# Kernel tuning notes

Measured on AMD Instinct MI355X. Metric: run time of the kernel, lower is better.

## Reference

```python
"""Hybrid post-norm decoder layer with two parallel token mixers (DEPTH layers).

Per layer i (residual stream h of shape (BATCH, SEQ, D_MODEL)):
  z = h @ w_in[i]  -> columns split into [qA | kA | vA | qB | kB | vB | gate_A | gate_B]
  mixer A: MoBA block-sparse causal attention (16 heads x 128, rotary, blocks of 256,
           per-query top-3 fully-past blocks by q . mean(k_block) + own block causal,
           selected blocks gathered)
  mixer B: sliding-window (128) grouped-query attention, 32 q heads / 4 kv heads x 64,
           rotary, learned per-head attention sinks, banded blocks of 128 queries
  merge:   m = sigmoid(gate_A) * (yA @ w_up_a) + sigmoid(gate_B) * (yB @ w_up_b); mix = m @ w_o
  h = LayerNorm1(alpha * h + mix)                       (DeepNorm post-norm)
  h = LayerNorm2(alpha * h + relu(h @ w_ff_up)^2 @ w_ff_down)
  h = h + sigmoid(h @ w_ple_gate) * (p[i] @ w_ple)       (per-layer input embedding)
Inputs: x (BATCH, SEQ, D_MODEL), p (DEPTH, BATCH, SEQ, 256), per-layer weights stacked on a
leading DEPTH axis. Output: (BATCH, SEQ, D_MODEL).
"""
import jax, jax.numpy as jnp
from jax import lax
import numpy as np

D_MODEL = 4096
BATCH = 4
SEQ = 2048
DEPTH = 1

A_HEAD_DIM = 128
A_WIDTH = D_MODEL // 2
A_HEADS = A_WIDTH // A_HEAD_DIM
MOBA_BLOCK = 256
MOBA_TOPK = 3
MOBA_Q_CHUNK = 16
B_HEAD_DIM = 64
B_WIDTH = D_MODEL // 2
B_Q_HEADS = B_WIDTH // B_HEAD_DIM
B_GROUP = 8
B_KV_HEADS = B_Q_HEADS // B_GROUP
B_KV_WIDTH = B_KV_HEADS * B_HEAD_DIM
WINDOW = 128
D_FF = 4 * D_MODEL
PLE_DIM = 256
ROPE_THETA = 10000.0
LN_EPS = 1e-5
DEEPNORM_ALPHA = (2.0 * DEPTH) ** 0.25
DEEPNORM_BETA = (8.0 * DEPTH) ** -0.25
IN_SIZES = (A_WIDTH, A_WIDTH, A_WIDTH, B_WIDTH, B_KV_WIDTH, B_KV_WIDTH, D_MODEL, D_MODEL)
IN_SPLITS = tuple(int(s) for s in np.cumsum(IN_SIZES)[:-1])
IN_TOTAL = int(sum(IN_SIZES))


def rope(x, pos):
    half = x.shape[-1] // 2
    inv_freq = ROPE_THETA ** (-jnp.arange(half, dtype=jnp.float32) / half)
    ang = pos.astype(jnp.float32)[:, None] * inv_freq[None, :]
    cos = jnp.cos(ang).astype(x.dtype)
    sin = jnp.sin(ang).astype(x.dtype)
    x1, x2 = x[..., :half], x[..., half:]
    return jnp.concatenate([x1 * cos - x2 * sin, x1 * sin + x2 * cos], axis=-1)


def layer_norm(x, g, b):
    xf = x.astype(jnp.float32)
    mu = jnp.mean(xf, axis=-1, keepdims=True)
    var = jnp.mean(jnp.square(xf - mu), axis=-1, keepdims=True)
    y = (xf - mu) * lax.rsqrt(var + LN_EPS) * g.astype(jnp.float32) + b.astype(jnp.float32)
    return y.astype(x.dtype)


def moba_attention(q, k, v):
    bsz, n_heads, seq, hd = q.shape
    n_blocks = -(-seq // MOBA_BLOCK)
    pad = n_blocks * MOBA_BLOCK - seq
    k_blocks = jnp.pad(k, ((0, 0), (0, 0), (0, pad), (0, 0))).reshape(bsz, n_heads, n_blocks, MOBA_BLOCK, hd)
    v_blocks = jnp.pad(v, ((0, 0), (0, 0), (0, pad), (0, 0))).reshape(bsz, n_heads, n_blocks, MOBA_BLOCK, hd)
    k_mean = jnp.mean(k_blocks.astype(jnp.float32), axis=3)
    top_k = min(MOBA_TOPK, max(n_blocks - 1, 1))
    scale = hd ** -0.5
    b_idx = jnp.arange(bsz)[:, None, None]
    h_idx = jnp.arange(n_heads)[None, :, None]
    blk_ids = jnp.arange(n_blocks)
    key_offsets = jnp.arange(MOBA_BLOCK)

    def attend_chunk(c):
        q0 = c * MOBA_Q_CHUNK
        qc = lax.dynamic_slice_in_dim(q, q0, MOBA_Q_CHUNK, axis=2)
        blk = q0 // MOBA_BLOCK
        q_pos = q0 + jnp.arange(MOBA_Q_CHUNK)
        gate = jnp.einsum('bhqd,bhnd->bhqn', qc.astype(jnp.float32), k_mean)
        gate = jnp.where(blk_ids < blk, gate, -jnp.inf)
        _, sel = lax.top_k(gate, top_k)
        valid = sel < blk
        flat = sel.reshape(bsz, n_heads, MOBA_Q_CHUNK * top_k)
        k_sel = k_blocks[b_idx, h_idx, flat].reshape(bsz, n_heads, MOBA_Q_CHUNK, top_k, MOBA_BLOCK, hd)
        v_sel = v_blocks[b_idx, h_idx, flat].reshape(bsz, n_heads, MOBA_Q_CHUNK, top_k, MOBA_BLOCK, hd)
        s_sel = jnp.einsum('bhqd,bhqkjd->bhqkj', qc, k_sel, preferred_element_type=jnp.float32) * scale
        s_sel = jnp.where(valid[..., None], s_sel, -jnp.inf)
        k_own = lax.dynamic_index_in_dim(k_blocks, blk, axis=2, keepdims=False)
        v_own = lax.dynamic_index_in_dim(v_blocks, blk, axis=2, keepdims=False)
        s_own = jnp.einsum('bhqd,bhjd->bhqj', qc, k_own, preferred_element_type=jnp.float32) * scale
        k_pos = blk * MOBA_BLOCK + key_offsets
        s_own = jnp.where(k_pos[None, :] <= q_pos[:, None], s_own, -jnp.inf)
        s = jnp.concatenate([s_sel.reshape(bsz, n_heads, MOBA_Q_CHUNK, top_k * MOBA_BLOCK), s_own], axis=-1)
        prob = jax.nn.softmax(s, axis=-1)
        p_sel = prob[..., :top_k * MOBA_BLOCK].reshape(bsz, n_heads, MOBA_Q_CHUNK, top_k, MOBA_BLOCK).astype(v.dtype)
        p_own = prob[..., top_k * MOBA_BLOCK:].astype(v.dtype)
        return (jnp.einsum('bhqkj,bhqkjd->bhqd', p_sel, v_sel)
                + jnp.einsum('bhqj,bhjd->bhqd', p_own, v_own))

    out = lax.map(attend_chunk, jnp.arange(seq // MOBA_Q_CHUNK))
    return out.transpose(1, 2, 0, 3, 4).reshape(bsz, n_heads, seq, hd)


def swa_sink_attention(q, k, v, sinks):
    bsz, n_kv, grp, seq, hd = q.shape
    n_qb = seq // WINDOW
    qb = q.reshape(bsz, n_kv, grp, n_qb, WINDOW, hd)

    def band(t):
        tp = jnp.pad(t, ((0, 0), (0, 0), (WINDOW, 0), (0, 0)))
        prev = tp[:, :, :seq].reshape(bsz, n_kv, n_qb, WINDOW, hd)
        cur = tp[:, :, WINDOW:].reshape(bsz, n_kv, n_qb, WINDOW, hd)
        return jnp.concatenate([prev, cur], axis=3)

    k_band, v_band = band(k), band(v)
    s = jnp.einsum('bkgnqd,bknjd->bkgnqj', qb, k_band, preferred_element_type=jnp.float32) * (hd ** -0.5)
    n = jnp.arange(n_qb)[:, None, None]
    q_abs = n * WINDOW + jnp.arange(WINDOW)[None, :, None]
    k_abs = n * WINDOW + jnp.arange(2 * WINDOW)[None, None, :] - WINDOW
    mask = (k_abs >= 0) & (k_abs <= q_abs) & (q_abs - k_abs < WINDOW)
    s = jnp.where(mask, s, -jnp.inf)
    sink_col = jnp.broadcast_to(sinks.astype(jnp.float32)[None, :, :, None, None, None], s.shape[:-1] + (1,))
    prob = jax.nn.softmax(jnp.concatenate([s, sink_col], axis=-1), axis=-1)[..., :-1]
    out = jnp.einsum('bkgnqj,bknjd->bkgnqd', prob.astype(v.dtype), v_band)
    return out.reshape(bsz, n_kv, grp, seq, hd)


def setup_inputs(seed: int = 0) -> dict:
    key = jax.random.key(seed)
    ks = jax.random.split(key, 16)
    f32 = jnp.float32
    nrm = lambda k, shape, s: jax.random.normal(k, shape, f32) * s
    col_scale = jnp.concatenate([
        jnp.ones((2 * A_WIDTH,), f32), jnp.full((A_WIDTH,), DEEPNORM_BETA, f32),
        jnp.ones((B_WIDTH + B_KV_WIDTH,), f32), jnp.full((B_KV_WIDTH,), DEEPNORM_BETA, f32),
        jnp.ones((2 * D_MODEL,), f32)])
    return {
        'x': nrm(ks[0], (BATCH, SEQ, D_MODEL), 1.0),
        'p': nrm(ks[1], (DEPTH, BATCH, SEQ, PLE_DIM), 1.0),
        'w_in': nrm(ks[2], (DEPTH, D_MODEL, IN_TOTAL), D_MODEL ** -0.5) * col_scale,
        'b_gate': nrm(ks[3], (DEPTH, 2, D_MODEL), 0.02),
        'sinks': nrm(ks[4], (DEPTH, B_Q_HEADS), 0.5),
        'w_up_a': nrm(ks[5], (DEPTH, A_WIDTH, D_MODEL), DEEPNORM_BETA * A_WIDTH ** -0.5),
        'w_up_b': nrm(ks[6], (DEPTH, B_WIDTH, D_MODEL), DEEPNORM_BETA * B_WIDTH ** -0.5),
        'w_o': nrm(ks[7], (DEPTH, D_MODEL, D_MODEL), DEEPNORM_BETA * D_MODEL ** -0.5),
        'ln1_g': 1.0 + nrm(ks[8], (DEPTH, D_MODEL), 0.02),
        'ln1_b': nrm(ks[9], (DEPTH, D_MODEL), 0.02),
        'w_ff_up': nrm(ks[10], (DEPTH, D_MODEL, D_FF), D_MODEL ** -0.5),
        'w_ff_down': nrm(ks[11], (DEPTH, D_FF, D_MODEL), DEEPNORM_BETA * D_FF ** -0.5),
        'ln2_g': 1.0 + nrm(ks[12], (DEPTH, D_MODEL), 0.02),
        'ln2_b': nrm(ks[13], (DEPTH, D_MODEL), 0.02),
        'w_ple': nrm(ks[14], (DEPTH, PLE_DIM, D_MODEL), PLE_DIM ** -0.5),
        'w_ple_gate': nrm(ks[15], (DEPTH, D_MODEL, D_MODEL), D_MODEL ** -0.5),
    }


def reference(x, p, w_in, b_gate, sinks, w_up_a, w_up_b, w_o, ln1_g, ln1_b,
              w_ff_up, w_ff_down, ln2_g, ln2_b, w_ple, w_ple_gate):
    bsz, seq, _ = x.shape
    pos = jnp.arange(seq)
    h = x
    for i in range(DEPTH):
        z = jnp.einsum('bsd,df->bsf', h, w_in[i])
        qa, ka, va, qb, kb, vb, ga, gb = jnp.split(z, IN_SPLITS, axis=-1)
        to_heads_a = lambda t: t.reshape(bsz, seq, A_HEADS, A_HEAD_DIM).transpose(0, 2, 1, 3)
        qa_h, ka_h, va_h = rope(to_heads_a(qa), pos), rope(to_heads_a(ka), pos), to_heads_a(va)
        ya = moba_attention(qa_h, ka_h, va_h).transpose(0, 2, 1, 3).reshape(bsz, seq, A_WIDTH)
        qb_h = rope(qb.reshape(bsz, seq, B_KV_HEADS, B_GROUP, B_HEAD_DIM).transpose(0, 2, 3, 1, 4), pos)
        to_heads_b = lambda t: t.reshape(bsz, seq, B_KV_HEADS, B_HEAD_DIM).transpose(0, 2, 1, 3)
        kb_h, vb_h = rope(to_heads_b(kb), pos), to_heads_b(vb)
        yb = swa_sink_attention(qb_h, kb_h, vb_h, sinks[i].reshape(B_KV_HEADS, B_GROUP))
        yb = yb.transpose(0, 3, 1, 2, 4).reshape(bsz, seq, B_WIDTH)
        gate_a = jax.nn.sigmoid(ga + b_gate[i, 0])
        gate_b = jax.nn.sigmoid(gb + b_gate[i, 1])
        merged = (gate_a * jnp.einsum('bsc,cd->bsd', ya, w_up_a[i])
                  + gate_b * jnp.einsum('bsc,cd->bsd', yb, w_up_b[i]))
        mix = jnp.einsum('bsd,de->bse', merged, w_o[i])
        h = layer_norm(DEEPNORM_ALPHA * h + mix, ln1_g[i], ln1_b[i])
        u = jnp.square(jax.nn.relu(jnp.einsum('bsd,df->bsf', h, w_ff_up[i])))
        ff = jnp.einsum('bsf,fd->bsd', u, w_ff_down[i])
        h = layer_norm(DEEPNORM_ALPHA * h + ff, ln2_g[i], ln2_b[i])
        ple = jnp.einsum('bsp,pd->bsd', p[i], w_ple[i])
        h = h + jax.nn.sigmoid(jnp.einsum('bsd,de->bse', h, w_ple_gate[i])) * ple
    return h
```

## Files before the change

### kernel.hip

```cpp
#include <hip/hip_runtime.h>
#include <cstdio>
#include <cstdint>
#include <cmath>
namespace pg8 {
#define PG8_LAS __attribute__((address_space(3)))
typedef unsigned short bf16_t;
typedef short bf16x8 __attribute__((ext_vector_type(8)));
typedef float f32x4 __attribute__((ext_vector_type(4)));
typedef unsigned u32x4 __attribute__((ext_vector_type(4)));
constexpr int BM = 256, BK = 64, HALF = 128, HTB = HALF * BK * 2  , STAGE_BYTES = 8 * HTB, NXCD = 8, WGM = 8;

__host__ __device__ __forceinline__ int lds_byte(int r, int c) { const int st = (r >> 4) * 2 + (c >> 5), rr = r & 15, cc = c & 31, ob = rr * 64 + cc * 2; return st * 1024 + (ob ^ (((ob >> 9) & 1) << 5)); }
__host__ __device__ __forceinline__ void stage_rc(int b, int& R, int& C) { const int st = b / 1024, sb = b % 1024, swz = sb ^ (((sb >> 9) & 1) << 5); R = (st >> 1) * 16 + swz / 64; C = (st & 1) * 32 + (swz % 64) / 2; }
__host__ __device__ __forceinline__ int perm32(int rho) { const int n = rho >> 4, i = rho & 15; return 8 * (i >> 2) + 4 * n + (i & 3); }

struct Unit { int pm, pn; };
struct Gemm { const bf16_t* A; const bf16_t* Bt; int M, N, K; float oscale; };
typedef int i32x8 __attribute__((ext_vector_type(8)));
typedef int i32x4v __attribute__((ext_vector_type(4)));
__device__ __forceinline__ i32x8 cat16(bf16x8 lo, bf16x8 hi) { const i32x4v a = __builtin_bit_cast(i32x4v, lo), b = __builtin_bit_cast(i32x4v, hi); return __builtin_shufflevector(a, b, 0, 1, 2, 3, 4, 5, 6, 7); }

struct StaticOrder {
    int nM, nN, nwg, G, c;
    __host__ __device__ void init(int M, int N, int G_, int c_) { nM = M / BM; nN = N / BM; nwg = nM * nN; G = G_; c = c_; }
// ... 169 lines not shown
#undef PG8_SA
#undef PG8_SB
#undef PG8_STAGE
#undef PG8_LDA
#undef PG8_LDB
#undef PG8_MMA
#undef PG8_WAIT_V
#undef PG8_WAIT_L
#undef PG8_BAR
#undef PG8_SCHED
}
}

constexpr int NWAVES = 8;
constexpr int BATCH = 4, SEQ = 2048, DM = 4096, M = BATCH * SEQ;
constexpr int AW = 2048, AHEADS = 16, AD = 128;
constexpr int BQH = 32, BKVH = 4, BD = 64, BKVW = 256, WIN = 128;
constexpr int NIN = 16896, DFF = 16384, PLE = 256;
constexpr int MBLK = 256, NBLK = SEQ / MBLK, TOPK = 3;
constexpr float LN_EPS = 1e-5f;
constexpr float ALPHA = 1.189207115002721f;
constexpr float LOG2E = 1.4426950408889634f;
constexpr float QSCALE_A = 0.08838834764831845f * LOG2E;
constexpr float QSCALE_B = 0.125f * LOG2E;
constexpr int NPH = 10;

constexpr size_t MiB = 1u << 20;
constexpr size_t WS_CTL = 0, CTL_ZERO_BYTES = 832 * 1024;
constexpr size_t WS_TABA = 1 * MiB;
constexpr size_t WS_TABB = 2 * MiB;
constexpr size_t WS_KMP  = 3 * MiB;
constexpr size_t WS_WIN  = 4 * MiB;
constexpr size_t WS_TA   = WS_WIN;
constexpr size_t WS_WUPA = 136 * MiB, WS_WUPB = 152 * MiB, WS_WO = 168 * MiB, WS_WPLE = 200 * MiB, WS_WPLEG = 202 * MiB;
constexpr size_t WS_WFFUP = 234 * MiB;
constexpr size_t WS_PLE  = 72 * MiB;
constexpr size_t WS_WFFDN = 362 * MiB;
constexpr size_t WS_XB   = 490 * MiB;
constexpr size_t WS_H1B  = WS_XB;
constexpr size_t WS_PB   = 554 * MiB;
constexpr size_t WS_QA = 558 * MiB, WS_KA = 590 * MiB, WS_VA = 622 * MiB, WS_QB = 654 * MiB, WS_KB = 686 * MiB, WS_VB = 690 * MiB, WS_GA = 694 * MiB, WS_GB = 758 * MiB;
constexpr size_t WS_MG   = WS_QA;
constexpr size_t WS_U    = WS_QA;
constexpr size_t WS_YA = 822 * MiB, WS_YB = 854 * MiB;
constexpr size_t WS_H2B  = WS_YA;
constexpr size_t WS_END  = 886 * MiB;
constexpr int CW_BAR = 4096;
constexpr size_t CB_ST1 = 256 * 1024, CB_ST2 = 384 * 1024, CB_C1F = 512 * 1024, CB_C2F = 640 * 1024, CB_C1G = 768 * 1024, CB_C2G = 800 * 1024;
constexpr size_t WS_CF32 = 3 * MiB + 512 * 1024;
constexpr float FXS = 4294967296.0f;
__device__ __forceinline__ void fx_add(long long* p, float v) { atomicAdd((unsigned long long*)p, (unsigned long long)(long long)(v * FXS)); }

constexpr int RING_OFF = 0, RING_BYTES = 131072;
constexpr int LDSCTL_OFF = RING_BYTES, MISC_OFF = LDSCTL_OFF + 320;
constexpr int LDS_BYTES = 147456;

#define GAS __attribute__((address_space(1)))
#define LAS __attribute__((address_space(3)))
typedef unsigned short bf16;
typedef float f32x4 __attribute__((ext_vector_type(4)));
typedef float f32x2 __attribute__((ext_vector_type(2)));
typedef unsigned u32x4 __attribute__((ext_vector_type(4)));
typedef unsigned u32x2 __attribute__((ext_vector_type(2)));
typedef unsigned char f8;
constexpr float F8S_X = 4.f, F8S_WIN = 512.f, F8S_Y = 64.f, F8S_WUP = 512.f, F8S_MG = 64.f, F8S_WO = 512.f;
__device__ __forceinline__ unsigned pk4f8(float a, float b, float c, float d) {
    a = __builtin_amdgcn_fmed3f(a, -448.f, 448.f); b = __builtin_amdgcn_fmed3f(b, -448.f, 448.f); c = __builtin_amdgcn_fmed3f(c, -448.f, 448.f); d = __builtin_amdgcn_fmed3f(d, -448.f, 448.f);
    unsigned w = 0u; w = __builtin_amdgcn_cvt_pk_fp8_f32(a, b, w, false); w = __builtin_amdgcn_cvt_pk_fp8_f32(c, d, w, true); return w;
}
#define LDS_WAIT() asm volatile("s_waitcnt lgkmcnt(0)" ::: "memory")
#define VM_WAIT() asm volatile("s_waitcnt vmcnt(0)" ::: "memory")

typedef __bf16 bf16x2_t __attribute__((ext_vector_type(2)));
__device__ __forceinline__ unsigned pk2(float lo, float hi) { const f32x2 v = {lo, hi}; const bf16x2_t b = __builtin_convertvector(v, bf16x2_t); return __builtin_bit_cast(unsigned, b); }
__device__ __forceinline__ float bflo(unsigned u) { return __uint_as_float(u << 16); }
__device__ __forceinline__ float bfhi(unsigned u) { return __uint_as_float(u & 0xffff0000u); }
__device__ __forceinline__ float sigmoidf_(float x) { return __builtin_amdgcn_rcpf(1.0f + __expf(-x)); }
__device__ __forceinline__ float wave_sum(float v) {
#pragma unroll
    for (int o = 1; o < 64; o <<= 1) v += __shfl_xor(v, o);
    return v;
}
__device__ __forceinline__ float wave_max(float v) {
#pragma unroll
    for (int o = 1; o < 64; o <<= 1) v = fmaxf(v, __shfl_xor(v, o));
    return v;
}

#define XB_TMO      128
#define XB_XCNT(j)  (256  + 64 * (j))
#define XB_XSUB(j)  (1280 + 64 * (j))
#define XB_XGEN(j)  (2304 + 64 * (j))
#define XB_TOP      3328
#define XB_TOPGEN   3392
#define XCD_BAR_WORDS 3456
#define XB_SPIN_CAP (1u << 18)

__device__ __forceinline__ unsigned xb_ld(unsigned* p)              { return __hip_atomic_load(p, __ATOMIC_RELAXED, __HIP_MEMORY_SCOPE_AGENT); }
__device__ __forceinline__ unsigned xb_add(unsigned* p, unsigned v) { return __hip_atomic_fetch_add(p, v, __ATOMIC_RELAXED, __HIP_MEMORY_SCOPE_AGENT); }
__device__ __forceinline__ unsigned xb_xcc_id() { return (unsigned)__builtin_amdgcn_s_getreg((3 << 11) | 20) & 0xFu; }
#define XB_SPIN(cond, bar) do { unsigned _sp = 0; while (cond) { __builtin_amdgcn_s_sleep(1); \
    if ((++_sp & 255u) == 0u) { if (xb_ld(&(bar)[XB_TMO])) break; if (_sp > XB_SPIN_CAP) { atomicAdd(&(bar)[XB_TMO], 1u); break; } } } } while (0)

struct XcdBarrier {
    unsigned* bar; unsigned x;
    volatile LAS unsigned* st;
};
// ... 242 lines not shown
            for (int m = 0; m < 4; ++m) { const int row = row0 + ai * 128 + m * 16; const f32x2 sr = ln_stats(st, row);
#pragma unroll
                for (int bj = 0; bj < 2; ++bj)
#pragma unroll
                    for (int n = 0; n < 2; ++n) { const int co = col0 + bj * 128 + n * 16; const size_t off = (size_t)row * DM + co;
                        const f32x4 gg = *(const f32x4*)(g + co), bb = *(const f32x4*)(b + co), cc1 = *(const f32x4*)(c1 + co), cc2 = *(const f32x4*)(c2 + co);
                        const f32x4 h = (*(const f32x4*)(out + off) - sr[0]) * sr[1] * gg + bb, a = (acc[ai][bj][m][n] - cc1 * sr[0]) * sr[1] + cc2;
                        const u32x2 pw = *(const u32x2*)(PLEp + off); const f32x4 pl = {bflo(pw.x), bfhi(pw.x), bflo(pw.y), bfhi(pw.y)};
                        f32x4 o; o[0] = h[0] + sigmoidf_(a[0]) * pl[0]; o[1] = h[1] + sigmoidf_(a[1]) * pl[1]; o[2] = h[2] + sigmoidf_(a[2]) * pl[2]; o[3] = h[3] + sigmoidf_(a[3]) * pl[3];
                        *(f32x4*)(out + off) = o; }
                asm volatile("" ::: "memory"); }
    }
};

template <bool FOLD> __device__ __forceinline__ void p0_transpose_item(const float* W, int K, int N, bf16* WT, int kb, int nb, int mode, int lane, const float* gf = nullptr, const float* bfv = nullptr, long long* c1 = nullptr, long long* c2 = nullptr) {
    int lane_ = lane; asm volatile("" : "+v"(lane_));
    const int kg = lane_ & 7, nq = lane_ >> 3, k0 = 64 * kb + 8 * kg, ns = 32 * nb + 4 * nq;
    const float* src = W + (size_t)k0 * N + ns;
    f32x4 v[8];
#pragma unroll
    for (int j = 0; j < 8; ++j) v[j] = __builtin_nontemporal_load((const f32x4*)(src + (size_t)j * N));
    f32x4 a1 = {0.f, 0.f, 0.f, 0.f}, a2 = {0.f, 0.f, 0.f, 0.f};
    if (FOLD) {
#pragma unroll
        for (int j = 0; j < 8; ++j) { const float gk = gf[k0 + j], bk = bfv[k0 + j]; a2 += v[j] * bk; v[j] = v[j] * gk; } }
    int drow = ns, dstep = 1;
    if (mode != 0) { const int HW = (mode == 1) ? 128 : 64, half = HW >> 1, hbase = ns & ~(HW - 1), d = ns & (HW - 1), t = d >= half ? 1 : 0, i = d - half * t; drow = hbase + 2 * i + t; dstep = 2; }
#pragma unroll
    for (int c = 0; c < 4; ++c) { u32x4 o; o.x = pk2(v[0][c], v[1][c]); o.y = pk2(v[2][c], v[3][c]); o.z = pk2(v[4][c], v[5][c]); o.w = pk2(v[6][c], v[7][c]);
        if (FOLD) a1[c] = ((bflo(o.x) + bfhi(o.x)) + (bflo(o.y) + bfhi(o.y))) + ((bflo(o.z) + bfhi(o.z)) + (bflo(o.w) + bfhi(o.w)));
        __builtin_nontemporal_store(o, (u32x4*)(WT + (size_t)(drow + c * dstep) * K + k0)); }
    if (FOLD) {
#pragma unroll
        for (int o = 1; o < 8; o <<= 1) {
#pragma unroll
            for (int c = 0; c < 4; ++c) { a1[c] += __shfl_xor(a1[c], o); a2[c] += __shfl_xor(a2[c], o); } }
        if (kg == 0) {
#pragma unroll
            for (int c = 0; c < 4; ++c) { fx_add(c1 + ns + c, a1[c]); fx_add(c2 + ns + c, a2[c]); } }
    }
}
__device__ __forceinline__ void p0_transpose_item_f8(const float* W, int K, int N, f8* WT, int kb, int nb, int mode, float scale, int lane) {
    const int kg = lane & 7, nq = lane >> 3, k0 = 128 * kb + 16 * kg, ns = 32 * nb + 4 * nq;
    const float* src = W + (size_t)k0 * N + ns;
    f32x4 v[16];
#pragma unroll
    for (int j = 0; j < 16; ++j) v[j] = __builtin_nontemporal_load((const f32x4*)(src + (size_t)j * N)) * scale;
    int drow = ns, dstep = 1;
    if (mode != 0) { const int HW = (mode == 1) ? 128 : 64, half = HW >> 1, hbase = ns & ~(HW - 1), d = ns & (HW - 1), t = d >= half ? 1 : 0, i = d - half * t; drow = hbase + 2 * i + t; dstep = 2; }
#pragma unroll
    for (int c = 0; c < 4; ++c) { u32x4 o; o.x = pk4f8(v[0][c], v[1][c], v[2][c], v[3][c]); o.y = pk4f8(v[4][c], v[5][c], v[6][c], v[7][c]); o.z = pk4f8(v[8][c], v[9][c], v[10][c], v[11][c]); o.w = pk4f8(v[12][c], v[13][c], v[14][c], v[15][c]);
        __builtin_nontemporal_store(o, (u32x4*)(WT + (size_t)(drow + c * dstep) * K + k0)); }
}
__device__ __forceinline__ void sincos_acc(float a, float& s, float& c) {
    const double x = (double)a, kd = rint(x * 0.63661977236758134308);
    double r = fma(-kd, 1.57079632679489655800e+00, x); r = fma(-kd, 6.12323399573676603587e-17, r);
    const double r2 = r * r;
    const double sp = r * (1.0 + r2 * (-1.0 / 6 + r2 * (1.0 / 120 + r2 * (-1.0 / 5040 + r2 * (1.0 / 362880 + r2 * (-1.0 / 39916800 + r2 * (1.0 / 6227020800.0)))))));
    const double cp = 1.0 + r2 * (-0.5 + r2 * (1.0 / 24 + r2 * (-1.0 / 720 + r2 * (1.0 / 40320 + r2 * (-1.0 / 3628800 + r2 * (1.0 / 479001600 + r2 * (-1.0 / 87178291200.0)))))));
    const int q = (int)kd & 3;
    const double sv = (q == 0) ? sp : (q == 1) ? cp : (q == 2) ? -sp : -cp, cv = (q == 0) ? cp : (q == 1) ? -sp : (q == 2) ? -cp : sp;
    s = (float)sv; c = (float)cv;
}

typedef short bf16x8 __attribute__((ext_vector_type(8)));
typedef short s16x4 __attribute__((ext_vector_type(4)));
typedef float f32x16 __attribute__((ext_vector_type(16)));
#define MFMA32(a, b, c) __builtin_amdgcn_mfma_f32_32x32x16_bf16((a), (b), (c), 0, 0, 0)
__device__ __forceinline__ bf16x8 pack8(const f32x16& p, int o) {
    u32x4 w; w.x = pk2(p[o], p[o + 1]); w.y = pk2(p[o + 2], p[o + 3]); w.z = pk2(p[o + 4], p[o + 5]); w.w = pk2(p[o + 6], p[o + 7]); return __builtin_bit_cast(bf16x8, w);
}
__device__ __forceinline__ bf16x8 cat44(s16x4 lo, s16x4 hi) { return (bf16x8){lo[0], lo[1], lo[2], lo[3], hi[0], hi[1], hi[2], hi[3]}; }
__device__ __forceinline__ float max16(const f32x16& p) {
    float a = fmaxf(fmaxf(p[0], p[1]), fmaxf(p[2], p[3])), b = fmaxf(fmaxf(p[4], p[5]), fmaxf(p[6], p[7])), c = fmaxf(fmaxf(p[8], p[9]), fmaxf(p[10], p[11])), d = fmaxf(fmaxf(p[12], p[13]), fmaxf(p[14], p[15]));
    return fmaxf(fmaxf(a, b), fmaxf(c, d));
}
constexpr int A_KP = 272, A_VP = 136;
constexpr int A_KT = 64 * A_KP, A_VT = 128 * A_VP;
constexpr int A_KM = 2 * (A_KT + A_VT);
__device__ __forceinline__ void moba_unit(int b, int h, int blk, const bf16* QA, const bf16* KA, const bf16* VA, const float* kmp, f8* YA, LAS unsigned char* lds, int tid) {
    const int lane = tid & 63, w = __builtin_amdgcn_readfirstlane(tid >> 6), r32 = lane & 31, hi = lane >> 5;
    const size_t rowb = (size_t)b * SEQ;
    const int qrel = 32 * w + r32;
    __syncthreads();
    LAS float* km = (LAS float*)(lds + A_KM);
    for (int i = tid; i < blk * AD; i += 512) { const int n = i >> 7, d = i & 127; const float* k0p = kmp + (size_t)((b * NBLK + n) * 2) * AW + h * AD + d; km[i] = (k0p[0] + k0p[AW]) * (1.0f / MBLK); }
    bf16x8 qf[8];
    { const bf16* qp = QA + (rowb + blk * MBLK + qrel) * AW + h * AD + 8 * hi;
#pragma unroll
      for (int st = 0; st < 8; ++st) qf[st] = *(const bf16x8*)(qp + 16 * st); }
    const int kkey = tid >> 4, kc = tid & 15;
    const bf16* kgp = KA + (rowb + kkey) * AW + h * AD + 8 * kc;
    const bf16* vgp = VA + (rowb + 2 * kkey) * AW + h * AD + 8 * kc;
    const int kls = kkey * A_KP + kc * 16, vls = (8 * kc) * A_VP + kkey * 4;
    u32x4 kr0, kr1, vr0, vr1;
#define A_LOAD(kbase) do { kr0 = *(const u32x4*)(kgp + (size_t)(kbase) * AW); kr1 = *(const u32x4*)(kgp + (size_t)((kbase) + 32) * AW); \
        vr0 = *(const u32x4*)(vgp + (size_t)(kbase) * AW); vr1 = *(const u32x4*)(vgp + (size_t)((kbase) + 1) * AW); } while (0)
#define A_STORE(buf) do { LAS unsigned char* kb_ = lds + (buf) * (A_KT + A_VT); LAS unsigned char* vb_ = kb_ + A_KT; \
        *(LAS u32x4*)(kb_ + kls) = kr0; *(LAS u32x4*)(kb_ + kls + 32 * A_KP) = kr1; \
        _Pragma("unroll") for (int e_ = 0; e_ < 4; ++e_) { const unsigned a_ = vr0[e_], b_ = vr1[e_]; \
            *(LAS unsigned*)(vb_ + vls + (2 * e_) * A_VP) = (a_ & 0xffffu) | (b_ << 16); *(LAS unsigned*)(vb_ + vls + (2 * e_ + 1) * A_VP) = (a_ >> 16) | (b_ & 0xffff0000u); } } while (0)
    A_LOAD(blk * MBLK); A_STORE(0);
    __syncthreads();
    unsigned sel = (blk <= TOPK) ? ((1u << blk) - 1u) : 0u;
    if (blk > TOPK) {
        float gt[NBLK];
// ... 101 lines not shown
            for (int st = 0; st < 4; ++st) s = MFMA32(*(const LAS bf16x8*)(ks_ + (32 * tile + r32) * B_KP + (16 * st + 8 * hi) * 2), qf[st], s);
            if (tt == 0 || tt == 4) {
#pragma unroll
                for (int r = 0; r < 16; ++r) { const int ki = 32 * tile + (r & 3) + 8 * (r >> 2) + 4 * hi; if (!(ki <= qi && qi - ki < WIN)) s[r] = -INFINITY; } }
            float tm = max16(s); tm = fmaxf(tm, __shfl_xor(tm, 32));
            const float mn = fmaxf(m, tm), al = __builtin_amdgcn_exp2f(m - mn); m = mn;
            float ls = 0.f;
#pragma unroll
            for (int r = 0; r < 16; ++r) { s[r] = __builtin_amdgcn_exp2f(s[r] - mn); ls += s[r]; }
            l = l * al + ls; o[0] = o[0] * al; o[1] = o[1] * al;
#pragma unroll
            for (int ks = 0; ks < 2; ++ks) { const bf16x8 pf = pack8(s, 8 * ks);
#pragma unroll
                for (int db = 0; db < 2; ++db) { const LAS unsigned char* vp = vs_ + (32 * db + r32) * B_VP + (32 * tile + 16 * ks + 4 * hi) * 2;
                    o[db] = MFMA32(cat44(*(const LAS s16x4*)vp, *(const LAS s16x4*)(vp + 16)), pf, o[db]); } }
        }
        l += __shfl_xor(l, 32);
        const float inv = F8S_Y / l;
        f8* yp = YB + (rowb + qrow) * 2048 + hq * BD + 4 * hi;
#pragma unroll
        for (int db = 0; db < 2; ++db)
#pragma unroll
            for (int g = 0; g < 4; ++g) *(unsigned*)(yp + 32 * db + 8 * g) = pk4f8(o[db][4 * g] * inv, o[db][4 * g + 1] * inv, o[db][4 * g + 2] * inv, o[db][4 * g + 3] * inv);
    }
}

struct Args { const float* in[16]; float* out; unsigned char* ws; float invf[64]; int ph_lo, ph_hi; };
__global__ void __launch_bounds__(NWAVES * 64, 2) mk_fwd(Args args) {
    extern __shared__ __attribute__((aligned(16))) unsigned char lds[];
    LAS unsigned char* L = (LAS unsigned char*)lds;
    volatile LAS unsigned* MISC = (volatile LAS unsigned*)(L + MISC_OFF);
    const int tid = threadIdx.x, lane = tid & 63, wave = __builtin_amdgcn_readfirstlane(tid >> 6);
    const int G = gridDim.x, bx = blockIdx.x;
    const int gw = bx * NWAVES + wave, NGW = G * NWAVES;
    unsigned char* ws = args.ws;
    const int lo = args.ph_lo, hi = args.ph_hi;
    for (int u = tid; u < (LDS_BYTES - LDSCTL_OFF) / 4; u += NWAVES * 64) ((LAS unsigned*)(L + LDSCTL_OFF))[u] = 0u;
    __syncthreads();
    XcdBarrier bar; bar.bar = (unsigned*)(ws + WS_CTL) + CW_BAR; bar.x = 0; bar.st = nullptr;
    if (hi - lo > 1) bar = xcd_barrier_post((unsigned*)(ws + WS_CTL) + CW_BAR, MISC + 8);
#ifndef MK_PHASE_MASK
#define MK_PHASE_MASK 0x3ff
#endif
#define IN(k) (((MK_PHASE_MASK >> (k)) & 1) && lo <= (k) && (k) < hi)
#define SEAM(k) do { if (IN(k) && IN((k) + 1)) xcd_barrier(bar); } while (0)
    const float* x = args.in[0];
    bf16* XB = (bf16*)(ws + WS_XB); bf16* PB = (bf16*)(ws + WS_PB);

    if (IN(0)) {
        for (int t = bx * (NWAVES * 64) + tid; t < SEQ * 64; t += G * NWAVES * 64) { const int pos = t >> 6, i = t & 63;
            const float ang = (float)pos * args.invf[i]; float s, c; sincos_acc(ang, s, c);
            ((f32x2*)(ws + WS_TABA))[t] = (f32x2){c, s};
            if ((i & 1) == 0) ((f32x2*)(ws + WS_TABB))[pos * 32 + (i >> 1)] = (f32x2){c, s}; }
        constexpr int I_IN = (DM / 128) * (NIN / 32);
        for (int it = gw; it < I_IN; it += NGW) { const int nblk = NIN / 32, kb = it / nblk, nb = it % nblk, n0 = 32 * nb;
            const int mode = (n0 < 2 * AW) ? 1 : (n0 < 3 * AW) ? 0 : (n0 < 3 * AW + 2048 + BKVW) ? 2 : 0;
            p0_transpose_item_f8(args.in[2], DM, NIN, (f8*)(ws + WS_WIN), kb, nb, mode, F8S_WIN, lane); }
        { constexpr int I_PL0 = (PLE / 64) * (DM / 32);
          for (int r = gw; r < I_PL0; r += NGW) p0_transpose_item<false>(args.in[14], PLE, DM, (bf16*)(ws + WS_WPLE), r / (DM / 32), r % (DM / 32), 0, lane); }
        { const size_t nthr = (size_t)G * NWAVES * 64, t0 = (size_t)bx * (NWAVES * 64) + tid;
#define CVT_ROWS(SRC, DST, NCH) for (size_t c = t0; c < (size_t)(NCH); c += 4 * nthr) { f32x4 a_[4], b_[4]; \
              _Pragma("unroll") for (int q = 0; q < 4; ++q) { const size_t cc = c + q * nthr; if (cc < (size_t)(NCH)) { a_[q] = __builtin_nontemporal_load((const f32x4*)(SRC) + 2 * cc); b_[q] = __builtin_nontemporal_load((const f32x4*)(SRC) + 2 * cc + 1); } } \
              _Pragma("unroll") for (int q = 0; q < 4; ++q) { const size_t cc = c + q * nthr; if (cc < (size_t)(NCH)) { u32x4 w; w.x = pk2(a_[q][0], a_[q][1]); w.y = pk2(a_[q][2], a_[q][3]); w.z = pk2(b_[q][0], b_[q][1]); w.w = pk2(b_[q][2], b_[q][3]); ((u32x4*)(DST))[cc] = w; } } }
          for (size_t c = t0; c < (size_t)M * DM / 16; c += nthr) { const f32x4* xp = (const f32x4*)x + 4 * c; f32x4 a_[4];
#pragma unroll
              for (int q = 0; q < 4; ++q) a_[q] = __builtin_nontemporal_load(xp + q) * F8S_X;
              u32x4 w; w.x = pk4f8(a_[0][0], a_[0][1], a_[0][2], a_[0][3]); w.y = pk4f8(a_[1][0], a_[1][1], a_[1][2], a_[1][3]); w.z = pk4f8(a_[2][0], a_[2][1], a_[2][2], a_[2][3]); w.w = pk4f8(a_[3][0], a_[3][1], a_[3][2], a_[3][3]);
              ((u32x4*)XB)[c] = w; }
          CVT_ROWS(args.in[1], PB, (size_t)M * PLE / 8);
#undef CVT_ROWS
        }
        VM_WAIT(); __syncthreads();
    }
    SEAM(0);
    if (IN(1)) {
        const bf16* WIN = (const bf16*)(ws + WS_WIN); const float* tabA = (const float*)(ws + WS_TABA); const float* tabB = (const float*)(ws + WS_TABB);
#define P1_CALL(MODE, nrow0, ncols, ...) do { pg8::Gemm g{XB, WIN + (size_t)(nrow0) * (DM / 2), M, (ncols), DM / 2, 1.0f / (F8S_X * F8S_WIN)}; pg8::StaticOrder S; S.init(M, (ncols), G, bx); \
            EpiZ<MODE> E{__VA_ARGS__}; pg8::gemm_phase<EpiZ<MODE>, pg8::StaticOrder, true, true, true>(L + RING_OFF, g, S, E); } while (0)
        P1_CALL(1, 0,    2048, (bf16*)(ws + WS_QA), nullptr, AW, QSCALE_A, tabA, nullptr, nullptr);
        P1_CALL(2, 2048, 2048, (bf16*)(ws + WS_KA), nullptr, AW, 1.0f, tabA, nullptr, (float*)(ws + WS_KMP));
        P1_CALL(0, 4096, 2048, (bf16*)(ws + WS_VA), nullptr, AW, 1.0f, nullptr, nullptr, nullptr);
        P1_CALL(3, 6144, 2048, (bf16*)(ws + WS_QB), nullptr, 2048, QSCALE_B, tabB, nullptr, nullptr);
        P1_CALL(4, 8704, 4096, (bf16*)(ws + WS_GA), nullptr, DM, 1.0f, nullptr, args.in[3], nullptr);
        P1_CALL(4, 12800, 4096, (bf16*)(ws + WS_GB), nullptr, DM, 1.0f, nullptr, args.in[3] + DM, nullptr);
        constexpr int TAILW = (M / 256) * (512 / 256);
        if (bx < TAILW || G <= TAILW) { P1_CALL(5, 8192, 512, (bf16*)(ws + WS_KB), (bf16*)(ws + WS_VB), BKVW, 1.0f, tabB, nullptr, nullptr);
            pg8::Gemm g{PB, (const bf16*)(ws + WS_WPLE), M, DM, PLE}; pg8::StaticOrder S; S.init(M, DM, (G <= TAILW) ? G : TAILW, bx);
            EpiPle E{(bf16*)(ws + WS_PLE)};
            pg8::gemm_phase<EpiPle, pg8::StaticOrder, true, true>(L + RING_OFF, g, S, E); }
#undef P1_CALL
        if (bx >= TAILW || G <= TAILW) {
            constexpr int I_UP = (AW / 128) * (DM / 32), I_O8 = (DM / 128) * (DM / 32), I_O = (DM / 64) * (DM / 32), I_FU = (DM / 64) * (DFF / 32), I_FD = (DFF / 64) * (DM / 32), I_PL = (PLE / 64) * (DM / 32);
            constexpr int NREST = 2 * I_UP + I_O8 + I_FU + I_FD + I_O;
            const int gw2 = (G <= TAILW) ? gw : (bx - TAILW) * NWAVES + wave, NGW2 = (G <= TAILW) ? NGW : (G - TAILW) * NWAVES;
            for (int it = gw2; it < NREST; it += NGW2) {
                int r = it;
                if (r < I_UP) { p0_transpose_item_f8(args.in[5], AW, DM, (f8*)(ws + WS_WUPA), r / (DM / 32), r % (DM / 32), 0, F8S_WUP, lane); continue; } r -= I_UP;
                if (r < I_UP) { p0_transpose_item_f8(args.in[6], AW, DM, (f8*)(ws + WS_WUPB), r / (DM / 32), r % (DM / 32), 0, F8S_WUP, lane); continue; } r -= I_UP;
                if (r < I_O8) { p0_transpose_item_f8(args.in[7], DM, DM, (f8*)(ws + WS_WO), r / (DM / 32), r % (DM / 32), 0, F8S_WO, lane); continue; } r -= I_O8;
                if (r < I_FU) { p0_transpose_item<true>(args.in[10], DM, DFF, (bf16*)(ws + WS_WFFUP), r / (DFF / 32), r % (DFF / 32), 0, lane, args.in[8], args.in[9], (long long*)(ws + CB_C1F), (long long*)(ws + CB_C2F)); continue; } r -= I_FU;
                if (r < I_FD) { p0_transpose_item<false>(args.in[11], DFF, DM, (bf16*)(ws + WS_WFFDN), r / (DM / 32), r % (DM / 32), 0, lane); continue; } r -= I_FD;
                p0_transpose_item<true>(args.in[15], DM, DM, (bf16*)(ws + WS_WPLEG), r / (DM / 32), r % (DM / 32), 0, lane, args.in[12], args.in[13], (long long*)(ws + CB_C1G), (long long*)(ws + CB_C2G));
            }
            VM_WAIT(); __syncthreads();
        }
    }
    SEAM(1);
    if (IN(2)) {
        { float* cf = (float*)(ws + WS_CF32); const int t = bx * (NWAVES * 64) + tid, T = G * NWAVES * 64;
          for (int i = t; i < 2 * DFF + 2 * DM; i += T) { const long long* srcp = (i < DFF) ? (const long long*)(ws + CB_C1F) + i : (i < 2 * DFF) ? (const long long*)(ws + CB_C2F) + (i - DFF)
                  : (i < 2 * DFF + DM) ? (const long long*)(ws + CB_C1G) + (i - 2 * DFF) : (const long long*)(ws + CB_C2G) + (i - 2 * DFF - DM);
              cf[i] = (float)((double)*srcp * (1.0 / 4294967296.0)); } }
        const int vcu = (G % 8 == 0) ? (bx % 8) * (G / 8) + bx / 8 : bx;
        for (int it = vcu; it < BATCH * AHEADS * 4; it += G) { const int bh = it >> 2, sidx = it & 3;
#pragma unroll 1
            for (int k = 0; k < 2; ++k) moba_unit(bh >> 4, bh & 15, k ? sidx : 7 - sidx, (const bf16*)(ws + WS_QA), (const bf16*)(ws + WS_KA), (const bf16*)(ws + WS_VA), (const float*)(ws + WS_KMP), (f8*)(ws + WS_YA), L + RING_OFF, tid); }
#pragma unroll 1
        for (int it = vcu; it < BATCH * BKVH * (SEQ / WIN); it += G) swa_unit(it >> 6, (it >> 4) & 3, it & 15, (const bf16*)(ws + WS_QB), (const bf16*)(ws + WS_KB), (const bf16*)(ws + WS_VB), args.in[4], (f8*)(ws + WS_YB), L + RING_OFF, tid);
        VM_WAIT(); __syncthreads();
    }
    SEAM(2);
    if (IN(3)) {
        { pg8::Gemm g{(const bf16*)(ws + WS_YA), (const bf16*)(ws + WS_WUPA), M, DM, AW / 2, 1.0f / (F8S_Y * F8S_WUP)}; pg8::StaticOrder S; S.init(M, DM, G, bx);
          EpiTA E{(bf16*)(ws + WS_TA), (const bf16*)(ws + WS_GA)};
          pg8::gemm_phase<EpiTA, pg8::StaticOrder, true, true, true>(L + RING_OFF, g, S, E); }
        VM_WAIT(); __syncthreads();
        { pg8::Gemm g{(const bf16*)(ws + WS_YB), (const bf16*)(ws + WS_WUPB), M, DM, AW / 2, 1.0f / (F8S_Y * F8S_WUP)}; pg8::StaticOrder S; S.init(M, DM, G, bx);
          EpiMG E{(const bf16*)(ws + WS_TA), (const bf16*)(ws + WS_GB), (f8*)(ws + WS_MG)};
          pg8::gemm_phase<EpiMG, pg8::StaticOrder, true, true, true>(L + RING_OFF, g, S, E); }
    }
    SEAM(3);
    if (IN(4)) {
        pg8::Gemm g{(const bf16*)(ws + WS_MG), (const bf16*)(ws + WS_WO), M, DM, DM / 2, 1.0f / (F8S_MG * F8S_WO)}; pg8::StaticOrder S; S.init(M, DM, G, bx);
        EpiRes<false> E{x, args.out, (bf16*)(ws + WS_H1B), nullptr, nullptr, nullptr, (long long*)(ws + CB_ST1)};
        pg8::gemm_phase<EpiRes<false>, pg8::StaticOrder, true, true, true>(L + RING_OFF, g, S, E);
    }
    do { if (IN(4) && IN(6)) xcd_barrier(bar); } while (0);
    if (IN(6)) {
        pg8::Gemm g{(const bf16*)(ws + WS_H1B), (const bf16*)(ws + WS_WFFUP), M, DFF, DM}; pg8::StaticOrder S; S.init(M, DFF, G, bx);
        EpiU E{(bf16*)(ws + WS_U), (const long long*)(ws + CB_ST1), (const float*)(ws + WS_CF32), (const float*)(ws + WS_CF32) + DFF};
        pg8::gemm_phase<EpiU, pg8::StaticOrder, true, true>(L + RING_OFF, g, S, E);
    }
    SEAM(6);
    if (IN(7)) {
        pg8::Gemm g{(const bf16*)(ws + WS_U), (const bf16*)(ws + WS_WFFDN), M, DM, DFF}; pg8::StaticOrder S; S.init(M, DM, G, bx);
        EpiRes<true> E{args.out, args.out, (bf16*)(ws + WS_H2B), (const long long*)(ws + CB_ST1), args.in[8], args.in[9], (long long*)(ws + CB_ST2)};
        pg8::gemm_phase<EpiRes<true>, pg8::StaticOrder, true, true>(L + RING_OFF, g, S, E);
    }
    do { if (IN(7) && IN(9)) xcd_barrier(bar); } while (0);
    if (IN(9)) {
        { pg8::Gemm g{(const bf16*)(ws + WS_H2B), (const bf16*)(ws + WS_WPLEG), M, DM, DM}; pg8::StaticOrder S; S.init(M, DM, G, bx);
          EpiFinal E{(const bf16*)(ws + WS_PLE), args.out, (const long long*)(ws + CB_ST2), args.in[12], args.in[13], (const float*)(ws + WS_CF32) + 2 * DFF, (const float*)(ws + WS_CF32) + 2 * DFF + DM};
          pg8::gemm_phase<EpiFinal, pg8::StaticOrder, true, true>(L + RING_OFF, g, S, E); }
    }
#undef IN
#undef SEAM
// ... 38 lines not shown
```

Before: 3.200 ms.

## Double-buffer weight transpose-convert through LDS with async global-to-LDS loads

The per-wave weight transpose/quantize items (fp8 and bf16 conversions of w_in, w_ple, w_up, w_o, w_ff, w_ple_gate) are rewritten into a generic descriptor-driven loop. Each wave issues global_load_lds into one LDS slot for the next item while it converts the current one from the other slot. This overlaps memory latency with conversion work, and the tiles shrink from 128 to 64 K-rows. The cost is a new LDS layout, a larger decode overhead per item, and more fx_add atomics for the LayerNorm-folded column sums.

```diff
diff --git a/kernel.hip b/kernel.hip
--- a/kernel.hip
+++ b/kernel.hip
@@ -245,7 +245,9 @@
 __device__ __forceinline__ void fx_add(long long* p, float v) { atomicAdd((unsigned long long*)p, (unsigned long long)(long long)(v * FXS)); }
 
 constexpr int RING_OFF = 0, RING_BYTES = 131072;
-constexpr int LDSCTL_OFF = RING_BYTES, MISC_OFF = LDSCTL_OFF + 320;
+constexpr int CV_CH = 1056, CV_SLOT = 8 * CV_CH, CV_WAVE = 2 * CV_SLOT;
+constexpr int LDSCTL_OFF = 8 * CV_WAVE, MISC_OFF = LDSCTL_OFF + 320;
+static_assert(LDSCTL_OFF >= RING_BYTES && LDSCTL_OFF % 16 == 0, "LDS map");
 constexpr int LDS_BYTES = 147456;
 
 #define GAS __attribute__((address_space(1)))
@@ -594,6 +596,49 @@
     for (int c = 0; c < 4; ++c) { u32x4 o; o.x = pk4f8(v[0][c], v[1][c], v[2][c], v[3][c]); o.y = pk4f8(v[4][c], v[5][c], v[6][c], v[7][c]); o.z = pk4f8(v[8][c], v[9][c], v[10][c], v[11][c]); o.w = pk4f8(v[12][c], v[13][c], v[14][c], v[15][c]);
         __builtin_nontemporal_store(o, (u32x4*)(WT + (size_t)(drow + c * dstep) * K + k0)); }
 }
+struct CvDesc { const float* W; unsigned char* WT; int K, N, kb, nb, kind  , mode; float scale; const float* gf; const float* bfv; long long* c1; long long* c2; };
+__device__ __forceinline__ void cv_issue(const CvDesc& d, LAS unsigned char* slot, int lane) {
+    const float* src = d.W + (size_t)(64 * d.kb + (lane >> 3)) * d.N + 32 * d.nb + 4 * (lane & 7);
+#pragma unroll
+    for (int j = 0; j < 8; ++j) __builtin_amdgcn_global_load_lds((const unsigned*)(src + (size_t)(8 * j) * d.N), (LAS unsigned*)(slot + j * CV_CH), 16, 0, 2);
+}
+__device__ __forceinline__ void cv_finish(const CvDesc& d, const LAS unsigned char* slot, int lane) {
+    const int kg = lane & 7, nq = lane >> 3, k0 = 64 * d.kb + 8 * kg, ns = 32 * d.nb + 4 * nq;
+    f32x4 v[8];
+#pragma unroll
+    for (int j = 0; j < 8; ++j) v[j] = *(const LAS f32x4*)(slot + kg * CV_CH + j * 128 + nq * 16);
+    int drow = ns, dstep = 1;
+    if (d.mode != 0) { const int HW = (d.mode == 1) ? 128 : 64, half = HW >> 1, hbase = ns & ~(HW - 1), dd = ns & (HW - 1), t = dd >= half ? 1 : 0, i = dd - half * t; drow = hbase + 2 * i + t; dstep = 2; }
+    if (d.kind == 2) {
+        const float sc = d.scale; f8* wt = (f8*)d.WT;
+#pragma unroll
+        for (int c = 0; c < 4; ++c) { u32x2 o; o.x = pk4f8(v[0][c] * sc, v[1][c] * sc, v[2][c] * sc, v[3][c] * sc); o.y = pk4f8(v[4][c] * sc, v[5][c] * sc, v[6][c] * sc, v[7][c] * sc);
+            __builtin_nontemporal_store(o, (u32x2*)(wt + (size_t)(drow + c * dstep) * d.K + k0)); }
+    } else {
+        bf16* wt = (bf16*)d.WT; f32x4 a1 = {0.f, 0.f, 0.f, 0.f}, a2 = {0.f, 0.f, 0.f, 0.f};
+        if (d.kind == 1) {
+#pragma unroll
+            for (int j = 0; j < 8; ++j) { const float gk = d.gf[k0 + j], bk = d.bfv[k0 + j]; a2 += v[j] * bk; v[j] = v[j] * gk; } }
+#pragma unroll
+        for (int c = 0; c < 4; ++c) { u32x4 o; o.x = pk2(v[0][c], v[1][c]); o.y = pk2(v[2][c], v[3][c]); o.z = pk2(v[4][c], v[5][c]); o.w = pk2(v[6][c], v[7][c]);
+            if (d.kind == 1) a1[c] = ((bflo(o.x) + bfhi(o.x)) + (bflo(o.y) + bfhi(o.y))) + ((bflo(o.z) + bfhi(o.z)) + (bflo(o.w) + bfhi(o.w)));
+            __builtin_nontemporal_store(o, (u32x4*)(wt + (size_t)(drow + c * dstep) * d.K + k0)); }
+        if (d.kind == 1) {
+#pragma unroll
+            for (int o = 1; o < 8; o <<= 1) {
+#pragma unroll
+                for (int c = 0; c < 4; ++c) { a1[c] += __shfl_xor(a1[c], o); a2[c] += __shfl_xor(a2[c], o); } }
+            if (kg == 0) {
+#pragma unroll
+                for (int c = 0; c < 4; ++c) { fx_add(d.c1 + ns + c, a1[c]); fx_add(d.c2 + ns + c, a2[c]); } } }
+    }
+}
+#define CV_RUN(lo_, hi_, cw_, ncw_, DECODE) do { LAS unsigned char* ring_ = L + RING_OFF + wave * CV_WAVE; int it_ = (lo_) + (cw_); \
+    if (it_ < (hi_)) { CvDesc dc_ = DECODE(it_); cv_issue(dc_, ring_, lane); int sl_ = 0; \
+        for (;;) { const int itn_ = it_ + (ncw_); const bool hn_ = itn_ < (hi_); CvDesc dn_ = dc_; \
+            if (hn_) { dn_ = DECODE(itn_); cv_issue(dn_, ring_ + (sl_ ^ 1) * CV_SLOT, lane); asm volatile("s_waitcnt vmcnt(8)" ::: "memory"); } else asm volatile("s_waitcnt vmcnt(0)" ::: "memory"); \
+            cv_finish(dc_, ring_ + sl_ * CV_SLOT, lane); asm volatile("s_waitcnt lgkmcnt(0)" ::: "memory"); \
+            if (!hn_) break; dc_ = dn_; it_ = itn_; sl_ ^= 1; } } } while (0)
 __device__ __forceinline__ void sincos_acc(float a, float& s, float& c) {
     const double x = (double)a, kd = rint(x * 0.63661977236758134308);
     double r = fma(-kd, 1.57079632679489655800e+00, x); r = fma(-kd, 6.12323399573676603587e-17, r);
@@ -801,12 +846,13 @@
             const float ang = (float)pos * args.invf[i]; float s, c; sincos_acc(ang, s, c);
             ((f32x2*)(ws + WS_TABA))[t] = (f32x2){c, s};
             if ((i & 1) == 0) ((f32x2*)(ws + WS_TABB))[pos * 32 + (i >> 1)] = (f32x2){c, s}; }
-        constexpr int I_IN = (DM / 128) * (NIN / 32);
-        for (int it = gw; it < I_IN; it += NGW) { const int nblk = NIN / 32, kb = it / nblk, nb = it % nblk, n0 = 32 * nb;
-            const int mode = (n0 < 2 * AW) ? 1 : (n0 < 3 * AW) ? 0 : (n0 < 3 * AW + 2048 + BKVW) ? 2 : 0;
-            p0_transpose_item_f8(args.in[2], DM, NIN, (f8*)(ws + WS_WIN), kb, nb, mode, F8S_WIN, lane); }
-        { constexpr int I_PL0 = (PLE / 64) * (DM / 32);
-          for (int r = gw; r < I_PL0; r += NGW) p0_transpose_item<false>(args.in[14], PLE, DM, (bf16*)(ws + WS_WPLE), r / (DM / 32), r % (DM / 32), 0, lane); }
+        constexpr int I_IN = (DM / 64) * (NIN / 32), I_PL0 = (PLE / 64) * (DM / 32);
+        auto dec0 = [&](int it) { CvDesc d{}; d.scale = 1.f;
+            if (it < I_IN) { const int nblk = NIN / 32, n0 = 32 * (it % nblk); d.W = args.in[2]; d.WT = ws + WS_WIN; d.K = DM; d.N = NIN; d.kb = it / nblk; d.nb = it % nblk; d.kind = 2; d.scale = F8S_WIN;
+                d.mode = (n0 < 2 * AW) ? 1 : (n0 < 3 * AW) ? 0 : (n0 < 3 * AW + 2048 + BKVW) ? 2 : 0; }
+            else { const int r = it - I_IN; d.W = args.in[14]; d.WT = ws + WS_WPLE; d.K = PLE; d.N = DM; d.kb = r / (DM / 32); d.nb = r % (DM / 32); d.kind = 0; d.mode = 0; }
+            return d; };
+        CV_RUN(0, I_IN + I_PL0, gw, NGW, dec0);
         { const size_t nthr = (size_t)G * NWAVES * 64, t0 = (size_t)bx * (NWAVES * 64) + tid;
 #define CVT_ROWS(SRC, DST, NCH) for (size_t c = t0; c < (size_t)(NCH); c += 4 * nthr) { f32x4 a_[4], b_[4]; \
               _Pragma("unroll") for (int q = 0; q < 4; ++q) { const size_t cc = c + q * nthr; if (cc < (size_t)(NCH)) { a_[q] = __builtin_nontemporal_load((const f32x4*)(SRC) + 2 * cc); b_[q] = __builtin_nontemporal_load((const f32x4*)(SRC) + 2 * cc + 1); } } \
@@ -839,18 +885,17 @@
             pg8::gemm_phase<EpiPle, pg8::StaticOrder, true, true>(L + RING_OFF, g, S, E); }
 #undef P1_CALL
         if (bx >= TAILW || G <= TAILW) {
-            constexpr int I_UP = (AW / 128) * (DM / 32), I_O8 = (DM / 128) * (DM / 32), I_O = (DM / 64) * (DM / 32), I_FU = (DM / 64) * (DFF / 32), I_FD = (DFF / 64) * (DM / 32), I_PL = (PLE / 64) * (DM / 32);
-            constexpr int NREST = 2 * I_UP + I_O8 + I_FU + I_FD + I_O;
+            constexpr int I_UP = (AW / 64) * (DM / 32), I_O = (DM / 64) * (DM / 32), I_FU = (DM / 64) * (DFF / 32), I_FD = (DFF / 64) * (DM / 32);
+            constexpr int NREST = 2 * I_UP + I_O + I_FU + I_FD + I_O;
             const int gw2 = (G <= TAILW) ? gw : (bx - TAILW) * NWAVES + wave, NGW2 = (G <= TAILW) ? NGW : (G - TAILW) * NWAVES;
-            for (int it = gw2; it < NREST; it += NGW2) {
-                int r = it;
-                if (r < I_UP) { p0_transpose_item_f8(args.in[5], AW, DM, (f8*)(ws + WS_WUPA), r / (DM / 32), r % (DM / 32), 0, F8S_WUP, lane); continue; } r -= I_UP;
-                if (r < I_UP) { p0_transpose_item_f8(args.in[6], AW, DM, (f8*)(ws + WS_WUPB), r / (DM / 32), r % (DM / 32), 0, F8S_WUP, lane); continue; } r -= I_UP;
-                if (r < I_O8) { p0_transpose_item_f8(args.in[7], DM, DM, (f8*)(ws + WS_WO), r / (DM / 32), r % (DM / 32), 0, F8S_WO, lane); continue; } r -= I_O8;
-                if (r < I_FU) { p0_transpose_item<true>(args.in[10], DM, DFF, (bf16*)(ws + WS_WFFUP), r / (DFF / 32), r % (DFF / 32), 0, lane, args.in[8], args.in[9], (long long*)(ws + CB_C1F), (long long*)(ws + CB_C2F)); continue; } r -= I_FU;
-                if (r < I_FD) { p0_transpose_item<false>(args.in[11], DFF, DM, (bf16*)(ws + WS_WFFDN), r / (DM / 32), r % (DM / 32), 0, lane); continue; } r -= I_FD;
-                p0_transpose_item<true>(args.in[15], DM, DM, (bf16*)(ws + WS_WPLEG), r / (DM / 32), r % (DM / 32), 0, lane, args.in[12], args.in[13], (long long*)(ws + CB_C1G), (long long*)(ws + CB_C2G));
-            }
+            auto decr = [&](int it) { CvDesc d{}; d.scale = 1.f; d.mode = 0; int r = it;
+                if (r < I_UP) { d.W = args.in[5]; d.WT = ws + WS_WUPA; d.K = AW; d.N = DM; d.kb = r / (DM / 32); d.nb = r % (DM / 32); d.kind = 2; d.scale = F8S_WUP; return d; } r -= I_UP;
+                if (r < I_UP) { d.W = args.in[6]; d.WT = ws + WS_WUPB; d.K = AW; d.N = DM; d.kb = r / (DM / 32); d.nb = r % (DM / 32); d.kind = 2; d.scale = F8S_WUP; return d; } r -= I_UP;
+                if (r < I_O)  { d.W = args.in[7]; d.WT = ws + WS_WO; d.K = DM; d.N = DM; d.kb = r / (DM / 32); d.nb = r % (DM / 32); d.kind = 2; d.scale = F8S_WO; return d; } r -= I_O;
+                if (r < I_FU) { d.W = args.in[10]; d.WT = ws + WS_WFFUP; d.K = DM; d.N = DFF; d.kb = r / (DFF / 32); d.nb = r % (DFF / 32); d.kind = 1; d.gf = args.in[8]; d.bfv = args.in[9]; d.c1 = (long long*)(ws + CB_C1F); d.c2 = (long long*)(ws + CB_C2F); return d; } r -= I_FU;
+                if (r < I_FD) { d.W = args.in[11]; d.WT = ws + WS_WFFDN; d.K = DFF; d.N = DM; d.kb = r / (DM / 32); d.nb = r % (DM / 32); d.kind = 0; return d; } r -= I_FD;
+                d.W = args.in[15]; d.WT = ws + WS_WPLEG; d.K = DM; d.N = DM; d.kb = r / (DM / 32); d.nb = r % (DM / 32); d.kind = 1; d.gf = args.in[12]; d.bfv = args.in[13]; d.c1 = (long long*)(ws + CB_C1G); d.c2 = (long long*)(ws + CB_C2G); return d; };
+            CV_RUN(0, NREST, gw2, NGW2, decr);
             VM_WAIT(); __syncthreads();
         }
     }
```

Result: no change. 3.156 ms (-1.4%).
